# Kernel optimization log

Measured on AMD Instinct MI355X. Metric: run time of the kernel, lower is better.

## Reference

```python
import math
import jax, jax.numpy as jnp
from jax import lax


D_MODEL = 1024
BATCH = 4
SEQ = 4096
DEPTH = 1
DEC_BATCH = 4
DEC_SEQ = 8192

D_MIX = D_MODEL
D_HYENA = D_MIX // 2
D_RET = D_MIX - D_HYENA
HYENA_ORDER = 2
N_RET_HEADS = 4
RET_HEAD_DIM = D_RET // N_RET_HEADS
RET_CHUNK = 128
D_FF = 2816
FILT_EMB = 33
FILT_BANDS = (FILT_EMB - 1) // 2
FILT_HIDDEN = 64
ROPE_BASE = 10000.0
NORM_EPS = 1e-6
HYENA_TARGET = 1e-2
FAST_DECAY_PCT = 0.3
SLOW_DECAY_PCT = 1.5
D_IN = (HYENA_ORDER + 1) * D_HYENA + 4 * D_RET


def rmsnorm(x, g):
    xf = x.astype(jnp.float32)
    y = xf * lax.rsqrt(jnp.mean(xf * xf, axis=-1, keepdims=True) + NORM_EPS)
    return (y * g.astype(jnp.float32)).astype(x.dtype)


def swiglu(h, w1, w3, w2):
    return (jax.nn.silu(h @ w1) * (h @ w3)) @ w2


def short_conv(u, w, b):
    L = u.shape[1]
    up = jnp.pad(u, ((0, 0), (1, 1), (0, 0)))
    return up[:, :L] * w[0] + up[:, 1:L + 1] * w[1] + up[:, 2:] * w[2] + b


def hyena_filters(L, w1, b1, w2, b2, w3, b3, w4, freq):
    f32 = jnp.float32
    t = jnp.linspace(0.0, 1.0, L, dtype=f32)[:, None]
    w = 2.0 * math.pi * jnp.arange(L, dtype=f32)[:, None] / L
    fb = jnp.linspace(1e-4, FILT_BANDS - 1, FILT_BANDS, dtype=f32)[None, :]
    z = jnp.concatenate([t, jnp.cos(fb * w), -jnp.sin(fb * w)], axis=-1)
    fr = freq.astype(f32)
    h = jnp.sin(fr * (z @ w1.astype(f32) + b1.astype(f32)))
    h = jnp.sin(fr * (h @ w2.astype(f32) + b2.astype(f32)))
    h = jnp.sin(fr * (h @ w3.astype(f32) + b3.astype(f32)))
    h = h @ w4.astype(f32)
    min_decay = math.log(HYENA_TARGET) / SLOW_DECAY_PCT
    max_decay = math.log(HYENA_TARGET) / FAST_DECAY_PCT
    deltas = jnp.linspace(min_decay, max_decay, D_HYENA, dtype=f32)
    window = jnp.exp(-t * jnp.abs(deltas)[None, :])
    h = h.reshape(L, HYENA_ORDER, 2, D_HYENA) * window[:, None, None, :]
    h = h / jnp.sum(jnp.abs(h), axis=0, keepdims=True)
    return jnp.transpose(h, (1, 2, 0, 3))


def bidir_long_conv(z, hf, hb):
    L = z.shape[1]
    k = jnp.concatenate([hf, jnp.zeros((1, hf.shape[1]), hf.dtype), hb[1:][::-1]], axis=0)
    Z = jnp.fft.rfft(z, n=2 * L, axis=1)
    K = jnp.fft.rfft(k, n=2 * L, axis=0)
    return jnp.fft.irfft(Z * K[None], n=2 * L, axis=1)[:, :L]


def hyena_mixer(u, sw, sb, fw1, fb1, fw2, fb2, fw3, fb3, fw4, freq, bias):
    L = u.shape[1]
    u = short_conv(u, sw, sb).astype(jnp.float32)
    v = u[..., :D_HYENA]
    gates = (u[..., D_HYENA:2 * D_HYENA], u[..., 2 * D_HYENA:])
    hs = hyena_filters(L, fw1, fb1, fw2, fb2, fw3, fb3, fw4, freq)
    bias = bias.astype(jnp.float32)
    z = v
    for n in range(HYENA_ORDER):
        z = gates[n] * (bidir_long_conv(z, hs[n, 0], hs[n, 1]) + bias[n] * z)
    return z


def rotary(x):
    L, d = x.shape[2], x.shape[3]
    inv = 1.0 / (ROPE_BASE ** (jnp.arange(0, d, 2, dtype=jnp.float32) / d))
    ang = jnp.arange(L, dtype=jnp.float32)[:, None] * inv[None, :]
    c, s = jnp.cos(ang), jnp.sin(ang)
    x1, x2 = x[..., :d // 2], x[..., d // 2:]
    return jnp.concatenate([x1 * c - x2 * s, x1 * s + x2 * c], axis=-1)


def retention_one_dir(q, k, v, lg, inclusive):
    B, H, L, d = q.shape
    C = RET_CHUNK
    n = L // C
    idx = jnp.arange(C, dtype=jnp.float32)
    diff = idx[:, None] - idx[None, :]
    mask = (diff >= 0) if inclusive else (diff > 0)
    Dm = jnp.where(mask[None], jnp.exp(jnp.maximum(diff, 0.0)[None] * lg[:, None, None]), 0.0)
    qc = q.reshape(B, H, n, C, d)
    kc = k.reshape(B, H, n, C, d)
    vc = v.reshape(B, H, n, C, d)
    s = jnp.einsum('bhncd,bhnjd->bhncj', qc, kc) * Dm[None, :, None]
    intra = jnp.einsum('bhncj,bhnje->bhnce', s, vc)
    wk = jnp.exp((C - 1 - idx)[None, :] * lg[:, None])
    wq = jnp.exp((idx + 1)[None, :] * lg[:, None])
    gC = jnp.exp(C * lg)
    kw = kc * wk[None, :, None, :, None]
    xs = (jnp.moveaxis(kw, 2, 0), jnp.moveaxis(vc, 2, 0))

    def step(R, kv):
        kk, vv = kv
        Rn = R * gC[None, :, None, None] + jnp.einsum('bhcd,bhce->bhde', kk, vv)
        return Rn, R

    _, states = lax.scan(step, jnp.zeros((B, H, d, d), jnp.float32), xs)
    cross = jnp.einsum('bhncd,nbhde->bhnce', qc * wq[None, :, None, :, None], states)
    return (intra + cross).reshape(B, H, L, d)


def retention_mixer(u, lg_f, lg_b):
    B, L, _ = u.shape
    u = u.astype(jnp.float32)

    def heads(t):
        return t.reshape(B, L, N_RET_HEADS, RET_HEAD_DIM).transpose(0, 2, 1, 3)

    q = rotary(heads(u[..., :D_RET]))
    k = rotary(heads(u[..., D_RET:2 * D_RET])) * (RET_HEAD_DIM ** -0.5)
    v = heads(u[..., 2 * D_RET:3 * D_RET])
    g = u[..., 3 * D_RET:]
    lg_f = lg_f.astype(jnp.float32)
    lg_b = lg_b.astype(jnp.float32)
    o_f = retention_one_dir(q, k, v, lg_f, True)
    o_b = jnp.flip(retention_one_dir(jnp.flip(q, 2), jnp.flip(k, 2), jnp.flip(v, 2), lg_b, False), 2)
    o = o_f + o_b
    o = o * lax.rsqrt(jnp.mean(o * o, axis=-1, keepdims=True) + NORM_EPS)
    o = o.transpose(0, 2, 1, 3).reshape(B, L, D_RET)
    return jax.nn.silu(g) * o


def _layer(x, p):
    h = rmsnorm(x, p['ffn1_pre_g'])
    x = x + 0.5 * rmsnorm(swiglu(h, p['ffn1_w1'], p['ffn1_w3'], p['ffn1_w2']), p['ffn1_post_g'])
    h = rmsnorm(x, p['mix_pre_g'])
    u = h @ p['w_in']
    nh = (HYENA_ORDER + 1) * D_HYENA
    y_h = hyena_mixer(u[..., :nh], p['short_w'], p['short_b'], p['filt_w1'], p['filt_b1'],
                      p['filt_w2'], p['filt_b2'], p['filt_w3'], p['filt_b3'], p['filt_w4'],
                      p['filt_freq'], p['hyena_bias'])
    y_r = retention_mixer(u[..., nh:], p['ret_log_decay_f'], p['ret_log_decay_b'])
    y = jnp.concatenate([y_h, y_r], axis=-1).astype(x.dtype) @ p['w_out']
    x = x + rmsnorm(y, p['mix_post_g'])
    h = rmsnorm(x, p['ffn2_pre_g'])
    x = x + 0.5 * rmsnorm(swiglu(h, p['ffn2_w1'], p['ffn2_w3'], p['ffn2_w2']), p['ffn2_post_g'])
    return x


def setup_inputs(seed: int = 0) -> dict:
    key = jax.random.key(seed)
    ks = jax.random.split(key, 32)
    f32 = jnp.float32

    def nrm(k, shape, scale):
        return jax.random.normal(k, shape, f32) * scale

    def gain(k):
        return 1.0 + 0.02 * jax.random.normal(k, (DEPTH, D_MODEL), f32)

    base = jnp.log(1.0 - 2.0 ** (-5.0 - jnp.arange(N_RET_HEADS, dtype=f32)))
    return {
        'x_prompt': jax.random.normal(ks[0], (BATCH, SEQ, D_MODEL), f32),
        'x_sample': jax.random.normal(ks[1], (DEC_BATCH, DEC_SEQ, D_MODEL), f32),
        'ffn1_pre_g': gain(ks[2]),
        'ffn1_w1': nrm(ks[3], (DEPTH, D_MODEL, D_FF), D_MODEL ** -0.5),
        'ffn1_w3': nrm(ks[4], (DEPTH, D_MODEL, D_FF), D_MODEL ** -0.5),
        'ffn1_w2': nrm(ks[5], (DEPTH, D_FF, D_MODEL), D_FF ** -0.5),
        'ffn1_post_g': gain(ks[6]),
        'mix_pre_g': gain(ks[7]),
        'w_in': nrm(ks[8], (DEPTH, D_MODEL, D_IN), D_MODEL ** -0.5),
        'short_w': nrm(ks[9], (DEPTH, 3, (HYENA_ORDER + 1) * D_HYENA), 3 ** -0.5),
        'short_b': nrm(ks[10], (DEPTH, (HYENA_ORDER + 1) * D_HYENA), 0.02),
        'filt_w1': nrm(ks[11], (DEPTH, FILT_EMB, FILT_HIDDEN), FILT_EMB ** -0.5),
        'filt_b1': nrm(ks[12], (DEPTH, FILT_HIDDEN), 0.1),
        'filt_w2': nrm(ks[13], (DEPTH, FILT_HIDDEN, FILT_HIDDEN), FILT_HIDDEN ** -0.5),
        'filt_b2': nrm(ks[14], (DEPTH, FILT_HIDDEN), 0.1),
        'filt_w3': nrm(ks[15], (DEPTH, FILT_HIDDEN, FILT_HIDDEN), FILT_HIDDEN ** -0.5),
        'filt_b3': nrm(ks[16], (DEPTH, FILT_HIDDEN), 0.1),
        'filt_w4': nrm(ks[17], (DEPTH, FILT_HIDDEN, HYENA_ORDER * 2 * D_HYENA), FILT_HIDDEN ** -0.5),
        'filt_freq': 1.0 + 0.1 * jax.random.normal(ks[18], (DEPTH, FILT_HIDDEN), f32),
        'hyena_bias': nrm(ks[19], (DEPTH, HYENA_ORDER, D_HYENA), 0.1),
        'ret_log_decay_f': base[None, :] * (1.0 + 0.02 * jax.random.normal(ks[20], (DEPTH, N_RET_HEADS), f32)),
        'ret_log_decay_b': base[None, :] * (1.0 + 0.02 * jax.random.normal(ks[21], (DEPTH, N_RET_HEADS), f32)),
        'w_out': nrm(ks[22], (DEPTH, D_MIX, D_MODEL), D_MIX ** -0.5),
        'mix_post_g': gain(ks[23]),
        'ffn2_pre_g': gain(ks[24]),
        'ffn2_w1': nrm(ks[25], (DEPTH, D_MODEL, D_FF), D_MODEL ** -0.5),
        'ffn2_w3': nrm(ks[26], (DEPTH, D_MODEL, D_FF), D_MODEL ** -0.5),
        'ffn2_w2': nrm(ks[27], (DEPTH, D_FF, D_MODEL), D_FF ** -0.5),
        'ffn2_post_g': gain(ks[28]),
    }


def reference(x_prompt, x_sample, ffn1_pre_g, ffn1_w1, ffn1_w3, ffn1_w2, ffn1_post_g,
              mix_pre_g, w_in, short_w, short_b, filt_w1, filt_b1, filt_w2, filt_b2,
              filt_w3, filt_b3, filt_w4, filt_freq, hyena_bias, ret_log_decay_f,
              ret_log_decay_b, w_out, mix_post_g, ffn2_pre_g, ffn2_w1, ffn2_w3, ffn2_w2,
              ffn2_post_g):
    def run(x):
        for l in range(DEPTH):
            p = dict(ffn1_pre_g=ffn1_pre_g[l], ffn1_w1=ffn1_w1[l], ffn1_w3=ffn1_w3[l],
                     ffn1_w2=ffn1_w2[l], ffn1_post_g=ffn1_post_g[l], mix_pre_g=mix_pre_g[l],
                     w_in=w_in[l], short_w=short_w[l], short_b=short_b[l],
                     filt_w1=filt_w1[l], filt_b1=filt_b1[l], filt_w2=filt_w2[l],
                     filt_b2=filt_b2[l], filt_w3=filt_w3[l], filt_b3=filt_b3[l],
                     filt_w4=filt_w4[l], filt_freq=filt_freq[l], hyena_bias=hyena_bias[l],
                     ret_log_decay_f=ret_log_decay_f[l], ret_log_decay_b=ret_log_decay_b[l],
                     w_out=w_out[l], mix_post_g=mix_post_g[l], ffn2_pre_g=ffn2_pre_g[l],
                     ffn2_w1=ffn2_w1[l], ffn2_w3=ffn2_w3[l], ffn2_w2=ffn2_w2[l],
                     ffn2_post_g=ffn2_post_g[l])
            x = _layer(x, p)
        return x

    y_prompt = run(x_prompt)
    y_sample = run(x_sample)
    return (y_prompt, y_sample)
```

## Files before the change

kernel.hip:

```cpp
#include <hip/hip_runtime.h>
#include <hip/hip_fp16.h>
#include <hip/hip_cooperative_groups.h>
#include <cstdio>
namespace cg = cooperative_groups;

#define LAS __attribute__((address_space(3)))
typedef unsigned short bf16_t;
typedef short bf16x8 __attribute__((ext_vector_type(8)));
typedef float f32x4 __attribute__((ext_vector_type(4)));
typedef float v2f __attribute__((ext_vector_type(2)));
typedef unsigned u32x4 __attribute__((ext_vector_type(4)));
typedef unsigned u32x2 __attribute__((ext_vector_type(2)));

#ifndef EXTRA_SYNCS
#define EXTRA_SYNCS 0
#endif
#ifndef REP7
#define REP7 1
#endif
#ifndef REP5
#define REP5 1
#endif
#ifndef REP_TR
#define REP_TR 1
// ... 217 lines not shown
            const int head = 2 * (u.pn & 1) + (wc >> 1), dd0 = (wc & 1) * 32 + 8 * fq;
            f32x4 cb[4], s16[4], s128[4];
            { const v2f* rp = rot + (size_t)(row0 - rb) * 64 + dd0; const v2f* r16 = rot + (size_t)16 * 64 + dd0; const v2f* r128 = rot + (size_t)128 * 64 + dd0;
#pragma unroll
              for (int i = 0; i < 4; ++i) { cb[i] = *(const f32x4*)(rp + 2 * i); s16[i] = *(const f32x4*)(r16 + 2 * i); s128[i] = *(const f32x4*)(r128 + 2 * i); } }
#pragma unroll
            for (int ai = 0; ai < 2; ++ai) {
                f32x4 cur[4];
#pragma unroll
                for (int i = 0; i < 4; ++i) { cur[i] = cb[i];
                    if (ai == 1) { f32x4 t; t[0] = cb[i][0] * s128[i][0] - cb[i][1] * s128[i][1]; t[1] = cb[i][0] * s128[i][1] + cb[i][1] * s128[i][0];
                        t[2] = cb[i][2] * s128[i][2] - cb[i][3] * s128[i][3]; t[3] = cb[i][2] * s128[i][3] + cb[i][3] * s128[i][2]; cur[i] = t; } }
#pragma unroll
                for (int m = 0; m < 4; ++m) { const int row = row0 + ai * HALF + m * 16;
                    if (m > 0) {
#pragma unroll
                        for (int i = 0; i < 4; ++i) { f32x4 t; t[0] = cur[i][0] * s16[i][0] - cur[i][1] * s16[i][1]; t[1] = cur[i][0] * s16[i][1] + cur[i][1] * s16[i][0];
                            t[2] = cur[i][2] * s16[i][2] - cur[i][3] * s16[i][3]; t[3] = cur[i][2] * s16[i][3] + cur[i][3] * s16[i][2]; cur[i] = t; } }
                    float o1[8], o2[8];
#pragma unroll
                    for (int n = 0; n < 2; ++n)
#pragma unroll
                        for (int j = 0; j < 4; ++j) { const int k = n * 4 + j; const float c = cur[k >> 1][(k & 1) * 2], sn = cur[k >> 1][(k & 1) * 2 + 1];
                            const float x1 = acc[ai][0][m][n][j], x2 = acc[ai][1][m][n][j];
                            o1[k] = (x1 * c - x2 * sn) * sc; o2[k] = (x1 * sn + x2 * c) * sc; }
                    bf16_t* dst = O + (size_t)row * 512 + head * 128 + dd0;
                    u32x4 w; w.x = cvt_pk_bf16(o1[0], o1[1]); w.y = cvt_pk_bf16(o1[2], o1[3]); w.z = cvt_pk_bf16(o1[4], o1[5]); w.w = cvt_pk_bf16(o1[6], o1[7]);
                    *(u32x4*)dst = w;
                    w.x = cvt_pk_bf16(o2[0], o2[1]); w.y = cvt_pk_bf16(o2[2], o2[3]); w.z = cvt_pk_bf16(o2[4], o2[5]); w.w = cvt_pk_bf16(o2[6], o2[7]);
                    *(u32x4*)(dst + 64) = w; } }
        } else {
            const int col0 = (u.pn - 4) * BM + wc * 32 + 8 * fq;
#pragma unroll
            for (int ai = 0; ai < 2; ++ai)
#pragma unroll
                for (int m = 0; m < 4; ++m) { bf16_t* rowp = SG + (size_t)(row0 + ai * HALF + m * 16) * 512 + col0;
#pragma unroll
                    for (int bj = 0; bj < 2; ++bj) { const f32x4 v0 = acc[ai][bj][m][0], v1 = acc[ai][bj][m][1];
                        u32x4 w; w.x = cvt_pk_bf16(silu_f(v0[0]), silu_f(v0[1])); w.y = cvt_pk_bf16(silu_f(v0[2]), silu_f(v0[3]));
                        w.z = cvt_pk_bf16(silu_f(v1[0]), silu_f(v1[1])); w.w = cvt_pk_bf16(silu_f(v1[2]), silu_f(v1[3]));
                        *(u32x4*)(rowp + bj * HALF) = w; } }
        }
    }
};
}
#define FFT_HD __device__ __forceinline__

FFT_HD v2f cmul(v2f a, v2f b) {
    v2f t, r;
    asm("v_pk_mul_f32 %0, %1, %2 op_sel_hi:[0,1]" : "=v"(t) : "v"(a), "v"(b));
    asm("v_pk_fma_f32 %0, %1, %2, %3 op_sel:[1,1,0] op_sel_hi:[1,0,1] neg_lo:[1,0,0]" : "=v"(r) : "v"(a), "v"(b), "v"(t));
    return r;
}
FFT_HD constexpr int brev_c(int x, int bits) { int r = 0; for (int i = 0; i < bits; ++i) r |= ((x >> i) & 1) << (bits - 1 - i); return r; }
template <int R> struct Log2R { static constexpr int v = (R == 32) ? 5 : (R == 16) ? 4 : (R == 8) ? 3 : (R == 4) ? 2 : 1; };
FFT_HD constexpr float cos32c(int i) {
    switch (i & 15) {
        case 0: return 1.0f; case 1: return 0.98078528040323043f; case 2: return 0.92387953251128674f; case 3: return 0.83146961230254524f;
        case 4: return 0.70710678118654752f; case 5: return 0.55557023301960218f; case 6: return 0.38268343236508977f; case 7: return 0.19509032201612825f;
        case 8: return 0.0f; case 9: return -0.19509032201612825f; case 10: return -0.38268343236508977f; case 11: return -0.55557023301960218f;
        case 12: return -0.70710678118654752f; case 13: return -0.83146961230254524f; case 14: return -0.92387953251128674f; default: return -0.98078528040323043f;
    }
}
FFT_HD constexpr float sin32c(int i) {
    switch (i & 15) {
        case 0: return 0.0f; case 1: return 0.19509032201612825f; case 2: return 0.38268343236508977f; case 3: return 0.55557023301960218f;
        case 4: return 0.70710678118654752f; case 5: return 0.83146961230254524f; case 6: return 0.92387953251128674f; case 7: return 0.98078528040323043f;
        case 8: return 1.0f; case 9: return 0.98078528040323043f; case 10: return 0.92387953251128674f; case 11: return 0.83146961230254524f;
        case 12: return 0.70710678118654752f; case 13: return 0.55557023301960218f; case 14: return 0.38268343236508977f; default: return 0.19509032201612825f;
    }
}
template <int R, bool INV> FFT_HD void dftR(v2f (&v)[R]) {
#pragma unroll
    for (int half = R / 2; half >= 1; half >>= 1) {
#pragma unroll
        for (int i = 0; i < R; ++i) {
            if ((i & half) == 0) {
                const int j = i + half;
                const int p = (i & (half - 1)) * (16 / half);
                const v2f a = v[i], b = v[j];
                v[i] = a + b;
                const v2f d = a - b;
                if (p == 0) { v[j] = d; }
                else if (p == 8) { v2f r; if (INV) { r.x = -d.y; r.y = d.x; } else { r.x = d.y; r.y = -d.x; } v[j] = r; }
                else {
                    const float c = cos32c(p), s = sin32c(p);
                    const v2f dsw = __builtin_shufflevector(d, d, 1, 0);
                    v2f sv; sv.x = INV ? -s : s; sv.y = INV ? s : -s;
                    v[j] = d * c + dsw * sv;
                }
            }
        }
    }
}
template <int R> FFT_HD void tw_brev(v2f (&v)[R], v2f w) {
    v2f wk = w;
#pragma unroll
    for (int k = 1; k < R; ++k) { const int i = brev_c(k, Log2R<R>::v); v[i] = cmul(v[i], wk); wk = cmul(wk, w); }
}
template <int R> FFT_HD void tw_nat(v2f (&v)[R], v2f w) {
    v2f wk = w;
#pragma unroll
    for (int k = 1; k < R; ++k) { v[k] = cmul(v[k], wk); wk = cmul(wk, w); }
}
FFT_HD int opaque_i(int x) {
#if defined(__HIP_DEVICE_COMPILE__)
    asm volatile("" : "+v"(x));
#endif
    return x;
}
FFT_HD v2f unit_root(float frac2  , bool conj) {
    float s, c;
    sincospif(frac2, &s, &c);
    v2f w; w.x = c; w.y = conj ? s : -s; return w;
}

template <int N1_, int N2_, int N3_, int NT_> struct FftCfg {
    static constexpr int N1 = N1_, N2 = N2_, N3 = N3_, NT = NT_, N = N1_ * N2_ * N3_, S1 = N2_ * N3_;
    static constexpr int RS0 = S1 + S1 / 16;
    static constexpr int RS = RS0 + (((RS0 * 2) % 64 == 0) ? 16 : 0);
    static constexpr int PHYS = N1_ * RS;
    static constexpr int P2 = (N1_ * N3_) / NT_;
    static constexpr int P3 = (N1_ * N2_) / NT_;
};

template <class C, class BUF> FFT_HD void pass1_fwd(v2f (&v)[32], int lt, BUF buf) {
    static_assert(C::N1 == 32 && C::S1 == C::NT, "cfg");
    dftR<32, false>(v);
    tw_brev<32>(v, unit_root(2.0f * (float)opaque_i(lt) / (float)C::N, false));
#pragma unroll
    for (int k = 0; k < 32; ++k) buf[lt + (lt >> 4) + k * C::RS] = v[brev_c(k, 5)];
}
template <class C, bool INV, class BUF> FFT_HD void pass2(int lt, BUF buf) {
#pragma unroll 1
    for (int q = 0; q < C::P2; ++q) {
        const int d = lt + q * C::NT, k1 = d / C::N3, n3 = d % C::N3, base = k1 * C::RS + n3;
        v2f v[C::N2];
#pragma unroll
        for (int j = 0; j < C::N2; ++j) v[j] = buf[base + j * 17];
        const v2f w = unit_root(2.0f * (float)opaque_i(n3) / (float)(C::N2 * C::N3), INV);
        if (!INV) { dftR<C::N2, false>(v); tw_brev<C::N2>(v, w); }
        else      { tw_nat<C::N2>(v, w); dftR<C::N2, true>(v); }
#pragma unroll
        for (int k = 0; k < C::N2; ++k) buf[base + k * 17] = v[brev_c(k, Log2R<C::N2>::v)];
    }
}
template <class C, class BUF> FFT_HD void pass3_filter(int lt, BUF buf, unsigned* ks, float bias) {
    static_assert(C::N3 == 16, "cfg");
#pragma unroll
    for (int q = 0; q < C::P3; ++q) {
        const int dd = lt + q * C::NT, base = (dd / C::N2) * C::RS + (dd % C::N2) * 17;
        v2f v[16];
#pragma unroll
        for (int j = 0; j < 16; ++j) v[j] = buf[base + j];
        dftR<16, false>(v);
#pragma unroll
        for (int k = 0; k < 16; ++k) { const v2f x = v[brev_c(k, 4)]; const __half2 hh = __floats2half2_rn(x.x + bias, x.y);
            ks[(q * 16 + k) * C::NT + lt] = __builtin_bit_cast(unsigned, hh); }
    }
}
template <class C, class BUF> FFT_HD void pass3_fused(int lt, BUF buf, const unsigned* ks) {
#pragma unroll
    for (int q = 0; q < C::P3; ++q) {
        const int dd = lt + q * C::NT, base = (dd / C::N2) * C::RS + (dd % C::N2) * 17;
        v2f v[16], u[16];
        unsigned kw[16];
#pragma unroll
        for (int k = 0; k < 16; ++k) kw[k] = ks[(q * 16 + k) * C::NT + lt];
#pragma unroll
        for (int j = 0; j < 16; ++j) v[j] = buf[base + j];
        dftR<16, false>(v);
#pragma unroll
        for (int k = 0; k < 16; ++k) { const float2 kf = __half22float2(__builtin_bit_cast(__half2, kw[k])); v2f kk; kk.x = kf.x; kk.y = kf.y; u[k] = cmul(v[brev_c(k, 4)], kk); }
        dftR<16, true>(u);
#pragma unroll
        for (int n = 0; n < 16; ++n) buf[base + n] = u[brev_c(n, 4)];
    }
}
template <class C, class BUF> FFT_HD void pass1_inv(v2f (&v)[32], int lt, BUF buf) {
#pragma unroll
    for (int k = 0; k < 32; ++k) v[k] = buf[lt + (lt >> 4) + k * C::RS];
    tw_nat<32>(v, unit_root(2.0f * (float)opaque_i(lt) / (float)C::N, true));
    dftR<32, true>(v);
}

__device__ __forceinline__ int perm_qk(int x) { const int head = x >> 7, d = x & 127; return (head >> 1) * 256 + (d >> 6) * 128 + (head & 1) * 64 + (d & 63); }

__device__ void transpose_strip(const float* __restrict__ src, int srcN, int k0, int n0, bf16_t* dst, int dstld, int job, LAS float* tile) {
    const int tid = opaque_i(threadIdx.x);
    {
        const int nn = tid & 255, kb = tid >> 8;
        float r[32];
#pragma unroll
        for (int i = 0; i < 32; ++i) r[i] = src[(size_t)(k0 + kb + 2 * i) * srcN + n0 + nn];
#pragma unroll
        for (int i = 0; i < 32; ++i) tile[(kb + 2 * i) * 257 + nn] = r[i];
    }
    __syncthreads();
    const int nn = tid >> 1, kh = (tid & 1) * 32, n = n0 + nn;
    int row = n;
    if (job == 0) row = (n >> 7) * 256 + (n & 127);
    else if (job == 1) row = (n >> 7) * 256 + 128 + (n & 127);
    else if (job == 3) {
        if (n < 1536) row = n;
        else if (n < 2048) row = 2048 + perm_qk(n - 1536);
        else if (n < 2560) row = 2560 + perm_qk(n - 2048);
        else if (n < 3072) row = 1536 + (n - 2560);
        else row = 3072 + (n - 3072);
    }
    bf16_t* dp = dst + (size_t)row * dstld + k0 + kh;
#pragma unroll
    for (int q = 0; q < 4; ++q) { const int kk = kh + q * 8;
        u32x4 w;
        w.x = pack_bf(tile[(kk + 0) * 257 + nn], tile[(kk + 1) * 257 + nn]); w.y = pack_bf(tile[(kk + 2) * 257 + nn], tile[(kk + 3) * 257 + nn]);
        w.z = pack_bf(tile[(kk + 4) * 257 + nn], tile[(kk + 5) * 257 + nn]); w.w = pack_bf(tile[(kk + 6) * 257 + nn], tile[(kk + 7) * 257 + nn]);
        *(u32x4*)(dp + q * 8) = w; }
    __syncthreads();
}

__device__ void phase0_transposes(const Params& p, LAS float* tile) {
    for (int t = blockIdx.x; t < 1344 * REP_TR; t += gridDim.x) {
        int r = t % 1344;
        if (r < 176) { transpose_strip(p.in[3], 2816, (r / 11) * 64, (r % 11) * 256, (bf16_t*)(p.ws + OFF_WUP1), 1024, 0, tile); continue; } r -= 176;
        if (r < 176) { transpose_strip(p.in[4], 2816, (r / 11) * 64, (r % 11) * 256, (bf16_t*)(p.ws + OFF_WUP1), 1024, 1, tile); continue; } r -= 176;
        if (r < 176) { transpose_strip(p.in[5], 1024, (r / 4) * 64, (r % 4) * 256, (bf16_t*)(p.ws + OFF_WDN1), 2816, 2, tile); continue; } r -= 176;
        if (r < 224) { transpose_strip(p.in[8], 3584, (r / 14) * 64, (r % 14) * 256, (bf16_t*)(p.ws + OFF_WIN), 1024, 3, tile); continue; } r -= 224;
        if (r < 64) { transpose_strip(p.in[22], 1024, (r / 4) * 64, (r % 4) * 256, (bf16_t*)(p.ws + OFF_WOUT), 1024, 2, tile); continue; } r -= 64;
        if (r < 176) { transpose_strip(p.in[25], 2816, (r / 11) * 64, (r % 11) * 256, (bf16_t*)(p.ws + OFF_WUP2), 1024, 0, tile); continue; } r -= 176;
        if (r < 176) { transpose_strip(p.in[26], 2816, (r / 11) * 64, (r % 11) * 256, (bf16_t*)(p.ws + OFF_WUP2), 1024, 1, tile); continue; } r -= 176;
        transpose_strip(p.in[27], 1024, (r / 4) * 64, (r % 4) * 256, (bf16_t*)(p.ws + OFF_WDN2), 2816, 2, tile);
    }
}

__device__ void phase0_rot(const Params& p) {
    v2f* rot = (v2f*)(p.ws + OFF_ROT);
    for (int i = blockIdx.x * 512 + threadIdx.x; i < 8192 * 64; i += gridDim.x * 512) {
        const int pos = i >> 6, f = i & 63;
        const float inv = 1.0f / powf(10000.0f, (float)(2 * f) / 128.0f);
        const float ang = (float)pos * inv;
        float s, c; sincosf(ang, &s, &c);
        v2f cs; cs.x = c; cs.y = s;
        rot[i] = cs;
    }
}

__device__ __forceinline__ const float* x_row(const Params& p, int r) { return r < T_P ? p.in[0] + (size_t)r * 1024 : p.in[1] + (size_t)(r - T_P) * 1024; }
__device__ __forceinline__ void load_bf_row(const char* base, int lane, float (&v)[16]) {
#pragma unroll
    for (int i = 0; i < 4; ++i) { const u32x2 w = *(const u32x2*)(base + (lane * 4 + 256 * i) * 2); v[4 * i] = bflo(w.x); v[4 * i + 1] = bfhi(w.x); v[4 * i + 2] = bflo(w.y); v[4 * i + 3] = bfhi(w.y); }
}
__device__ __forceinline__ void store_bf_row(char* base, int lane, const float (&v)[16]) {
#pragma unroll
    for (int i = 0; i < 4; ++i) { u32x2 w; w.x = pack_bf(v[4 * i], v[4 * i + 1]); w.y = pack_bf(v[4 * i + 2], v[4 * i + 3]); *(u32x2*)(base + (lane * 4 + 256 * i) * 2) = w; }
}
__device__ __forceinline__ void load_f_row(const float* base, int lane, float (&v)[16]) {
#pragma unroll
    for (int i = 0; i < 4; ++i) { const f32x4 w = *(const f32x4*)(base + lane * 4 + 256 * i); v[4 * i] = w[0]; v[4 * i + 1] = w[1]; v[4 * i + 2] = w[2]; v[4 * i + 3] = w[3]; }
}
__device__ __forceinline__ float row_rs(const float (&v)[16]) { float ss = 0.f;
#pragma unroll
    for (int i = 0; i < 16; ++i) ss += v[i] * v[i];
    ss = wave_sum(ss); return rsqrtf(ss * (1.0f / 1024.0f) + 1e-6f); }

__device__ void row_phase(const Params& p, int mode, const float* g0p, const float* g1p, int rep = 1) {
    const int lane = threadIdx.x & 63, gw = blockIdx.x * 8 + (threadIdx.x >> 6), nw = gridDim.x * 8;
    float g0[16], g1[16];
    load_f_row(g0p, lane, g0);
    if (g1p) load_f_row(g1p, lane, g1);
    for (int rr = gw; rr < T_ALL * rep; rr += nw) {
        const int r = rr % T_ALL;
        char* slot = (char*)p.out + (size_t)r * 4096;
        float x[16]; load_f_row(x_row(p, r), lane, x);
        if (mode == 0) {
            const float rs = row_rs(x); float h[16];
#pragma unroll
            for (int i = 0; i < 16; ++i) h[i] = x[i] * rs * g0[i];
            store_bf_row(slot + 2048, lane, h);
        } else {
            float f[16]; load_bf_row(slot + 2048, lane, f);
            const float rs = row_rs(f);
            float d[16];
            if (mode >= 2) load_bf_row(slot, lane, d);
            const float sc = (mode == 2) ? 1.0f : 0.5f;
            if (mode == 3) {
#pragma unroll
                for (int i = 0; i < 4; ++i) { f32x4 w;
#pragma unroll
                    for (int j = 0; j < 4; ++j) w[j] = x[4 * i + j] + d[4 * i + j] + sc * f[4 * i + j] * rs * g0[4 * i + j];
                    *(f32x4*)(slot + (lane * 4 + 256 * i) * 4) = w; }
            } else {
                float xn[16];
#pragma unroll
                for (int i = 0; i < 16; ++i) { float b = sc * f[i] * rs * g0[i]; if (mode == 2) b += d[i]; d[i] = b; xn[i] = x[i] + b; }
                store_bf_row(slot, lane, d);
                const float rs2 = row_rs(xn); float h[16];
#pragma unroll
                for (int i = 0; i < 16; ++i) h[i] = xn[i] * rs2 * g1[i];
                store_bf_row(slot + 2048, lane, h);
            }
        }
    }
}

__device__ void filter_unit(const Params& p, int unit, LAS unsigned char* lds) {
    const int Lsel = unit >= 64 ? 1 : 0, L = Lsel ? 8192 : 4096, t0 = (Lsel ? unit - 64 : unit) * 64;
    LAS float* zs = (LAS float*)lds;
    LAS float* hA = zs + 64 * 33;
    LAS float* hB = hA + 64 * 65;
    LAS float* Ws = hB + 64 * 65;
    LAS bf16_t* h3b = (LAS bf16_t*)(Ws + 64 * 64);
    LAS bf16_t* w4t = h3b + 64 * 72;
    const int tid = threadIdx.x;
    const float* W1 = p.in[11]; const float* B1 = p.in[12]; const float* W2 = p.in[13]; const float* B2 = p.in[14];
    const float* W3 = p.in[15]; const float* B3 = p.in[16]; const float* W4 = p.in[17]; const float* FR = p.in[18];
    __syncthreads();
    if (tid < 64) {
        const int t = t0 + tid;
        zs[tid * 33] = (float)t / (float)(L - 1);
        const float w = 6.283185307179586f * (float)t / (float)L;
#pragma unroll 1
        for (int b = 0; b < 16; ++b) { const float fb = 1e-4f + (float)b * ((15.0f - 1e-4f) / 15.0f); const float a = fb * w; float s, c; sincosf(a, &s, &c);
            zs[tid * 33 + 1 + b] = c; zs[tid * 33 + 17 + b] = -s; }
    }
    for (int i = tid; i < 33 * 64; i += 512) Ws[i] = W1[i];
    __syncthreads();
    const int t = tid & 63, kg = tid >> 6;
#pragma unroll 1
    for (int layer = 0; layer < 3; ++layer) {
        const LAS float* hin = layer == 0 ? zs : (layer == 1 ? hA : hB);
        LAS float* hout = layer == 1 ? hB : hA;
        const int istr = layer == 0 ? 33 : 65, nin = layer == 0 ? 33 : 64;
        const float* Bp = layer == 0 ? B1 : (layer == 1 ? B2 : B3);
        float a[8];
#pragma unroll
        for (int i = 0; i < 8; ++i) a[i] = Bp[kg * 8 + i];
#pragma unroll 4
        for (int j = 0; j < nin; ++j) { const float hv = hin[t * istr + j];
            const f32x4 w0 = *(const LAS f32x4*)(Ws + j * 64 + kg * 8), w1 = *(const LAS f32x4*)(Ws + j * 64 + kg * 8 + 4);
            a[0] += hv * w0[0]; a[1] += hv * w0[1]; a[2] += hv * w0[2]; a[3] += hv * w0[3]; a[4] += hv * w1[0]; a[5] += hv * w1[1]; a[6] += hv * w1[2]; a[7] += hv * w1[3]; }
        __syncthreads();
        const float* Wn = layer == 0 ? W2 : W3;
        if (layer < 2) for (int i = tid; i < 64 * 64; i += 512) Ws[i] = Wn[i];
#pragma unroll
        for (int i = 0; i < 8; ++i) { const float hv = sinf(FR[kg * 8 + i] * a[i]); if (layer < 2) hout[t * 65 + kg * 8 + i] = hv; else h3b[t * 72 + kg * 8 + i] = f2bf(hv); }
        __syncthreads();
    }
    const int wid = tid >> 6, lane = tid & 63, lr = lane & 15, lq = lane >> 4;
    bf16x8 afr[4][2];
#pragma unroll
    for (int mt = 0; mt < 4; ++mt)
#pragma unroll
        for (int ks = 0; ks < 2; ++ks) afr[mt][ks] = *(const LAS bf16x8*)(h3b + (16 * mt + lr) * 72 + 32 * ks + lq * 8);
    __half* hraw = (__half*)(p.ws + OFF_HRAW) + (Lsel ? (size_t)2048 * 4096 : (size_t)0);
#pragma unroll 1
    for (int quarter = 0; quarter < 4; ++quarter) {
#pragma unroll 4
        for (int i = 0; i < 64; ++i) { const int k = i, col = tid;
            w4t[col * 68 + k] = f2bf(W4[(size_t)k * 2048 + quarter * 512 + col]); }
        __syncthreads();
        f32x4 acc[4][4];
#pragma unroll
        for (int mt = 0; mt < 4; ++mt)
#pragma unroll
            for (int nt = 0; nt < 4; ++nt) acc[mt][nt] = (f32x4){0.f, 0.f, 0.f, 0.f};
#pragma unroll
        for (int nt = 0; nt < 4; ++nt)
#pragma unroll
            for (int ks = 0; ks < 2; ++ks) { const LAS bf16_t* bp = w4t + (64 * wid + 16 * nt + lr) * 68 + 32 * ks + lq * 8;
                const u32x2 b0 = *(const LAS u32x2*)bp, b1 = *(const LAS u32x2*)(bp + 4);
                u32x4 bw; bw.x = b0.x; bw.y = b0.y; bw.z = b1.x; bw.w = b1.y;
                const bf16x8 bfr = __builtin_bit_cast(bf16x8, bw);
#pragma unroll
                for (int mt = 0; mt < 4; ++mt) acc[mt][nt] = __builtin_amdgcn_mfma_f32_16x16x32_bf16(afr[mt][ks], bfr, acc[mt][nt], 0, 0, 0); }
#pragma unroll
        for (int nt = 0; nt < 4; ++nt) { const int col = quarter * 512 + 64 * wid + 16 * nt + lr, c = col & 511;
            const float ad = 3.0701134573253944f + (float)c * ((15.350567286626972f - 3.0701134573253944f) / 511.0f);
#pragma unroll
            for (int mt = 0; mt < 4; ++mt) { const int tt = t0 + 16 * mt + lq * 4;
                __half2 h01 = __floats2half2_rn(acc[mt][nt][0] * expf(-((float)(tt + 0) / (float)(L - 1)) * ad), acc[mt][nt][1] * expf(-((float)(tt + 1) / (float)(L - 1)) * ad));
                __half2 h23 = __floats2half2_rn(acc[mt][nt][2] * expf(-((float)(tt + 2) / (float)(L - 1)) * ad), acc[mt][nt][3] * expf(-((float)(tt + 3) / (float)(L - 1)) * ad));
                u32x2 w; w.x = __builtin_bit_cast(unsigned, h01); w.y = __builtin_bit_cast(unsigned, h23);
                *(u32x2*)(hraw + (size_t)col * L + tt) = w; } }
        __syncthreads();
// ... 349 lines not shown
__device__ __forceinline__ XcdBarrier xcd_barrier_post(unsigned* bar, volatile LAS unsigned* st) {
    XcdBarrier b; b.bar = bar; b.x = xb_xcc_id(); b.st = st;
    if (threadIdx.x == 0) (void)xb_add(&bar[XB_XCNT(b.x)], 1u);
    return b;
}
__device__ __forceinline__ void xcd_barrier_complete(unsigned* bar, unsigned x, unsigned& nloc, unsigned& nx) {
    const unsigned G = gridDim.x * gridDim.y * gridDim.z;
    unsigned sum, cnt, mine, sp = 0u;
    for (;;) {
        sum = 0u; cnt = 0u; mine = 0u;
#pragma unroll
        for (unsigned j = 0; j < 16; ++j) { const unsigned c = xb_ld(&bar[XB_XCNT(j)]); sum += c; cnt += (c > 0u) ? 1u : 0u; mine = (j == x) ? c : mine; }
        if (sum == G) break;
        __builtin_amdgcn_s_sleep(1);
        if ((++sp & 255u) == 0u) { if (xb_ld(&bar[XB_TMO])) break; if (sp > XB_SPIN_CAP) { atomicAdd(&bar[XB_TMO], 1u); break; } }
    }
    nloc = mine > 0u ? mine : 1u; nx = cnt > 0u ? cnt : 1u;
}

__device__ __forceinline__ void xcd_barrier(const XcdBarrier& b) {
    asm volatile("s_waitcnt vmcnt(0)" ::: "memory");
    __syncthreads();
    if (threadIdx.x == 0) {
        unsigned* bar = b.bar;
        __builtin_amdgcn_s_waitcnt(0);
        unsigned nloc = b.st[0], nx = b.st[1];
        if (nloc == 0u) { xcd_barrier_complete(bar, b.x, nloc, nx); b.st[0] = nloc; b.st[1] = nx; }
        const unsigned old = xb_add(&bar[XB_XSUB(b.x)], 1u);
        const unsigned gen = old / nloc;
        if (old + 1u == (gen + 1u) * nloc) {
            __builtin_amdgcn_fence(__ATOMIC_RELEASE, "agent");
            asm volatile("s_waitcnt vmcnt(0)" ::: "memory");
            const unsigned og = xb_add(&bar[XB_TOP], 1u);
            const unsigned tg = og / nx;
            if (og + 1u == (tg + 1u) * nx) xb_add(&bar[XB_TOPGEN], 1u);
            else XB_SPIN(xb_ld(&bar[XB_TOPGEN]) == tg, bar);
            __builtin_amdgcn_fence(__ATOMIC_ACQUIRE, "agent");
            xb_add(&bar[XB_XGEN(b.x)], 1u);
            asm volatile("s_waitcnt vmcnt(0)" ::: "memory");
        } else {
            XB_SPIN(xb_ld(&bar[XB_XGEN(b.x)]) == gen, bar);
            __builtin_amdgcn_fence(__ATOMIC_ACQUIRE, "agent");
            asm volatile("s_waitcnt vmcnt(0)" ::: "memory");
        }
    }
    __syncthreads();
}


__device__ __attribute__((noinline)) void xcd_barrier_call(unsigned* bar, unsigned x, volatile LAS unsigned* st) { XcdBarrier b; b.bar = bar; b.x = x; b.st = st; xcd_barrier(b); }

typedef FftCfg<32, 32, 16, 512> CfgBig;
typedef FftCfg<32, 16, 16, 256> CfgSmall;

#define PHASE_SYNC() do { if (ph_hi - ph_lo > 1) xcd_barrier_call(xb.bar, xb.x, xb.st); } while (0)
#ifndef HY_REP
#define HY_REP 1
#endif
#ifndef DUP_MASK
#define DUP_MASK 0
#endif
#ifndef PHASE_MASK
#define PHASE_MASK 0x1fff
#endif
#define RUN(ph) (((PHASE_MASK >> (ph)) & 1) && ph_lo <= (ph) && (ph) < ph_hi)

__global__ void __launch_bounds__(512, 2) hybrid_forward(Params p) {
    cg::grid_group grid = cg::this_grid();
    extern __shared__ __attribute__((aligned(16))) unsigned char smem[];
    LAS unsigned char* lds = (LAS unsigned char*)smem;
    const int ph_lo = p.ph_lo, ph_hi = p.ph_hi;
    const int tid = threadIdx.x;
    bf16_t* slotB = (bf16_t*)((char*)p.out + 2048);
    pg8::StaticOrder S;
    volatile LAS unsigned* xb_words = (volatile LAS unsigned*)(lds + SMEM_BYTES);
    if (tid < 4) xb_words[tid] = 0u;
    __syncthreads();
    XcdBarrier xb = xcd_barrier_post((unsigned*)(p.ws + OFF_BAR), xb_words);

    if (RUN(0)) { auto phf = [&]() {
        phase0_transposes(p, (LAS float*)lds);
        phase0_rot(p);
        for (int u = blockIdx.x; u < 192 * REP_FILT; u += gridDim.x) filter_unit(p, u % 192, lds);
        row_phase(p, 0, p.in[2], nullptr, REP_ROW0);
    }; phf(); if ((DUP_MASK >> 0) & 1) phf(); }
    if (ph_lo < 1 && ph_hi > 1) grid.sync();
    if (RUN(1)) { auto phf = [&]() {
        pg8::Gemm g{slotB, (const bf16_t*)(p.ws + OFF_WUP1), T_ALL, 5632, 1024, 2048, 1024, 1 << 30, 0l};
        S.init(g.M, g.N, gridDim.x, blockIdx.x);
        pg8::gemm_phase(lds, g, S, pg8::EpiSwiglu{(bf16_t*)(p.ws + OFF_G), 2816});
    }; phf(); if ((DUP_MASK >> 1) & 1) phf(); }
    if (ph_lo < 2 && ph_hi > 2) PHASE_SYNC();
    if (RUN(2)) { auto phf = [&]() {
        pg8::Gemm g{(const bf16_t*)(p.ws + OFF_G), (const bf16_t*)(p.ws + OFF_WDN1), T_ALL, 1024, 2816, 2816, 2816, 1 << 30, 0l};
        S.init(g.M, g.N, gridDim.x, blockIdx.x);
        pg8::gemm_phase(lds, g, S, pg8::EpiBf16{slotB, 2048});
    }; phf(); if ((DUP_MASK >> 2) & 1) phf(); }
    if (ph_lo < 3 && ph_hi > 3) { PHASE_SYNC();
#pragma unroll 1
        for (int rep = 0; rep < EXTRA_SYNCS; ++rep) xcd_barrier_call(xb.bar, xb.x, xb.st); }
    if (RUN(3)) { auto phf = [&]() { row_phase(p, 1, p.in[6], p.in[7]); }; phf(); if ((DUP_MASK >> 3) & 1) phf(); }
    if (ph_lo < 4 && ph_hi > 4) PHASE_SYNC();
    if (RUN(4)) { auto phf = [&]() {
        {
            pg8::Gemm g{(const bf16_t*)(p.ws + OFF_WIN), slotB, 2048, T_ALL, 1024, 1024, 2048, 1 << 30, 0l};
            S.init(g.M, g.N, gridDim.x, blockIdx.x);
            pg8::gemm_phase(lds, g, S, pg8::EpiCT{(bf16_t*)(p.ws + OFF_CT)});
        }
        {
            pg8::Gemm g{slotB, (const bf16_t*)(p.ws + OFF_WIN) + (size_t)2048 * 1024, T_ALL, 1536, 1024, 2048, 1024, 1 << 30, 0l};
            S.init(g.M, g.N, gridDim.x, (blockIdx.x + gridDim.x / 2) % gridDim.x);
            pg8::gemm_phase(lds, g, S, pg8::EpiQKG{(bf16_t*)(p.ws + OFF_Q), (bf16_t*)(p.ws + OFF_K), (bf16_t*)(p.ws + OFF_SG), (const v2f*)(p.ws + OFF_ROT)});
        }
    }; phf(); if ((DUP_MASK >> 4) & 1) phf(); }
    if (ph_lo < 5 && ph_hi > 5) PHASE_SYNC();
    if (RUN(5)) { auto phf = [&]() { for (int u = blockIdx.x; u < 1536 * REP5; u += gridDim.x) ret_state_unit(p, u % 1536, lds); }; phf(); if ((DUP_MASK >> 5) & 1) phf(); }
    if (ph_lo < 6 && ph_hi > 6) PHASE_SYNC();
    int rep6 = 0;
    if (RUN(6)) { auto phf = [&]() {
        if (rep6++ == 0) ret_scan(p);
        LAS v2f* buf = (LAS v2f*)lds; LAS float* red = (LAS float*)(lds + FFT_BYTES); LAS unsigned short* stg = (LAS unsigned short*)(lds + FFT_BYTES + 1024);
        unsigned* zscr = (unsigned*)(p.ws + WS_END) + (size_t)blockIdx.x * 16384;
        unsigned* kscr = (unsigned*)(p.ws + OFF_WUP1) + (size_t)blockIdx.x * 16384;
        for (int u = blockIdx.x; u < 512 * HY_REP; u += gridDim.x) hyena_channel<CfgBig>(p, buf, red, stg, kscr, zscr, tid, 1, u & 511, u >= 512 * (HY_REP - 1));
        for (int u = blockIdx.x; u < 256 * HY_REP; u += gridDim.x) { const int hb = tid >> 8; hyena_channel<CfgSmall>(p, buf + hb * CfgSmall::PHYS, red + hb * 32, stg + hb * 4096, kscr + hb * 8192, zscr + hb * 8192, tid & 255, 0, (u & 255) * 2 + hb, u >= 256 * (HY_REP - 1)); }
    }; phf(); if ((DUP_MASK >> 6) & 1) phf(); }
    if (ph_lo < 7 && ph_hi > 7) PHASE_SYNC();
    if (RUN(7)) { auto phf = [&]() { for (int u = blockIdx.x; u < 1536 * REP7; u += gridDim.x) ret_out_unit(p, u % 1536, lds, u >= 1536 * (REP7 - 1));
        for (int u = blockIdx.x; u < 1536; u += gridDim.x) yh_transpose_tile(p, u, (LAS bf16_t*)lds); }; phf(); if ((DUP_MASK >> 7) & 1) phf(); }
    if (ph_lo < 8 && ph_hi > 8) PHASE_SYNC();
    if (RUN(8)) { auto phf = [&]() {
        pg8::Gemm g{(const bf16_t*)(p.ws + OFF_KT), (const bf16_t*)(p.ws + OFF_WOUT), T_ALL, 1024, 1024, 512, 1024, 8, (long)OFF_Q - (long)OFF_KT - 8 * 128};
        S.init(g.M, g.N, gridDim.x, blockIdx.x);
        pg8::gemm_phase(lds, g, S, pg8::EpiBf16{slotB, 2048});
    }; phf(); if ((DUP_MASK >> 8) & 1) phf(); }
    if (ph_lo < 9 && ph_hi > 9) PHASE_SYNC();
    if (RUN(9)) { auto phf = [&]() { row_phase(p, 2, p.in[23], p.in[24]); }; phf(); if ((DUP_MASK >> 9) & 1) phf(); }
    if (ph_lo < 10 && ph_hi > 10) PHASE_SYNC();
    if (RUN(10)) { auto phf = [&]() {
        pg8::Gemm g{slotB, (const bf16_t*)(p.ws + OFF_WUP2), T_ALL, 5632, 1024, 2048, 1024, 1 << 30, 0l};
        S.init(g.M, g.N, gridDim.x, blockIdx.x);
        pg8::gemm_phase(lds, g, S, pg8::EpiSwiglu{(bf16_t*)(p.ws + OFF_G), 2816});
    }; phf(); if ((DUP_MASK >> 10) & 1) phf(); }
    if (ph_lo < 11 && ph_hi > 11) PHASE_SYNC();
    if (RUN(11)) { auto phf = [&]() {
        pg8::Gemm g{(const bf16_t*)(p.ws + OFF_G), (const bf16_t*)(p.ws + OFF_WDN2), T_ALL, 1024, 2816, 2816, 2816, 1 << 30, 0l};
        S.init(g.M, g.N, gridDim.x, blockIdx.x);
        pg8::gemm_phase(lds, g, S, pg8::EpiBf16{slotB, 2048});
    }; phf(); if ((DUP_MASK >> 11) & 1) phf(); }
    if (ph_lo < 12 && ph_hi > 12) PHASE_SYNC();
    if (RUN(12)) { auto phf = [&]() { row_phase(p, 3, p.in[28], nullptr); }; phf(); if ((DUP_MASK >> 12) & 1) phf(); }
}

#ifndef MULTI_LAUNCH
#define MULTI_LAUNCH 0
#endif
extern "C" void kernel_launch(void* const* d_in, const int* in_sizes, int n_in, void* d_out, int out_size, void* d_ws, size_t ws_size, hipStream_t stream) {
    static int grid_blocks = 0;
    if (!grid_blocks) {
        hipFuncSetAttribute((const void*)hybrid_forward, hipFuncAttributeMaxDynamicSharedMemorySize, SMEM_BYTES + 16);
        int dev = 0, cus = 0, per_cu = 0;
        hipGetDevice(&dev);
        hipDeviceGetAttribute(&cus, hipDeviceAttributeMultiprocessorCount, dev);
        hipOccupancyMaxActiveBlocksPerMultiprocessor(&per_cu, hybrid_forward, 512, SMEM_BYTES + 16);
        grid_blocks = cus * per_cu;
        if (grid_blocks <= 0 || grid_blocks > 256) grid_blocks = 256;
    }
    Params p{};
    for (int i = 0; i < 29; ++i) p.in[i] = (const float*)d_in[i];
    p.out = (float*)d_out; p.ws = (char*)d_ws;
#if MULTI_LAUNCH
    for (int ph = 0; ph < 13; ++ph) { p.ph_lo = ph; p.ph_hi = ph + 1; hipLaunchKernelGGL(hybrid_forward, dim3(256), dim3(512), 0, stream, p); }
#else
    p.ph_lo = 0; p.ph_hi = 13;
    hipMemsetAsync((char*)d_ws + OFF_BAR, 0, XCD_BAR_WORDS * 4, stream);
    void* args[] = {&p};
    hipError_t e = hipLaunchCooperativeKernel((void*)hybrid_forward, dim3(grid_blocks), dim3(512), args, SMEM_BYTES + 16, stream);
    if (e != hipSuccess) fprintf(stderr, "cooperative launch failed: %s\n", hipGetErrorString(e));
#endif
}
```

Before: 2.918 ms.

## Shrink weight-transpose tiles, template row phases with two rows per wave, simplify FFT butterfly

The phase-0 weight transposes now use 64x64 tiles, one per iteration, in place of 64x256 strips. This gives four times as many smaller work units to spread across blocks, with one 16-byte store per thread. The row-normalisation phases are templated on mode and process two rows per wave per iteration so more loads are in flight. The FFT butterfly drops its special case for the quarter-turn twiddle and writes the complex rotation out by hand. That may add a few multiplies on the p==8 path and raises register pressure in the row phases.

```diff
diff --git a/kernel.hip b/kernel.hip
--- a/kernel.hip
+++ b/kernel.hip
@@ -323,12 +323,12 @@
                 v[i] = a + b;
                 const v2f d = a - b;
                 if (p == 0) { v[j] = d; }
-                else if (p == 8) { v2f r; if (INV) { r.x = -d.y; r.y = d.x; } else { r.x = d.y; r.y = -d.x; } v[j] = r; }
                 else {
                     const float c = cos32c(p), s = sin32c(p);
-                    const v2f dsw = __builtin_shufflevector(d, d, 1, 0);
-                    v2f sv; sv.x = INV ? -s : s; sv.y = INV ? s : -s;
-                    v[j] = d * c + dsw * sv;
+                    v2f r;
+                    if (INV) { r.x = d.x * c - d.y * s; r.y = d.x * s + d.y * c; }
+                    else     { r.x = d.x * c + d.y * s; r.y = d.y * c - d.x * s; }
+                    v[j] = r;
                 }
             }
         }
@@ -427,19 +427,16 @@
 
 __device__ __forceinline__ int perm_qk(int x) { const int head = x >> 7, d = x & 127; return (head >> 1) * 256 + (d >> 6) * 128 + (head & 1) * 64 + (d & 63); }
 
-__device__ void transpose_strip(const float* __restrict__ src, int srcN, int k0, int n0, bf16_t* dst, int dstld, int job, LAS float* tile) {
-    const int tid = opaque_i(threadIdx.x);
-    {
-        const int nn = tid & 255, kb = tid >> 8;
-        float r[32];
-#pragma unroll
-        for (int i = 0; i < 32; ++i) r[i] = src[(size_t)(k0 + kb + 2 * i) * srcN + n0 + nn];
-#pragma unroll
-        for (int i = 0; i < 32; ++i) tile[(kb + 2 * i) * 257 + nn] = r[i];
-    }
-    __syncthreads();
-    const int nn = tid >> 1, kh = (tid & 1) * 32, n = n0 + nn;
-    int row = n;
+__device__ void transpose_tile(const float* __restrict__ src, int srcN, int k0, int n0, bf16_t* dst, int dstld, int job, LAS float* tile) {
+    const int tid = threadIdx.x;
+#pragma unroll
+    for (int i = 0; i < 8; ++i) { const int kk = (tid >> 6) + i * 8, nn = tid & 63; tile[kk * 65 + nn] = src[(size_t)(k0 + kk) * srcN + n0 + nn]; }
+    __syncthreads();
+    const int nn = tid >> 3, kk8 = (tid & 7) * 8, n = n0 + nn;
+    u32x4 w;
+    w.x = pack_bf(tile[(kk8 + 0) * 65 + nn], tile[(kk8 + 1) * 65 + nn]); w.y = pack_bf(tile[(kk8 + 2) * 65 + nn], tile[(kk8 + 3) * 65 + nn]);
+    w.z = pack_bf(tile[(kk8 + 4) * 65 + nn], tile[(kk8 + 5) * 65 + nn]); w.w = pack_bf(tile[(kk8 + 6) * 65 + nn], tile[(kk8 + 7) * 65 + nn]);
+    int row = n, row2 = -1;
     if (job == 0) row = (n >> 7) * 256 + (n & 127);
     else if (job == 1) row = (n >> 7) * 256 + 128 + (n & 127);
     else if (job == 3) {
@@ -449,27 +446,22 @@
         else if (n < 3072) row = 1536 + (n - 2560);
         else row = 3072 + (n - 3072);
     }
-    bf16_t* dp = dst + (size_t)row * dstld + k0 + kh;
-#pragma unroll
-    for (int q = 0; q < 4; ++q) { const int kk = kh + q * 8;
-        u32x4 w;
-        w.x = pack_bf(tile[(kk + 0) * 257 + nn], tile[(kk + 1) * 257 + nn]); w.y = pack_bf(tile[(kk + 2) * 257 + nn], tile[(kk + 3) * 257 + nn]);
-        w.z = pack_bf(tile[(kk + 4) * 257 + nn], tile[(kk + 5) * 257 + nn]); w.w = pack_bf(tile[(kk + 6) * 257 + nn], tile[(kk + 7) * 257 + nn]);
-        *(u32x4*)(dp + q * 8) = w; }
+    *(u32x4*)(dst + (size_t)row * dstld + k0 + kk8) = w;
+    if (row2 >= 0) *(u32x4*)(dst + (size_t)row2 * dstld + k0 + kk8) = w;
     __syncthreads();
 }
 
 __device__ void phase0_transposes(const Params& p, LAS float* tile) {
-    for (int t = blockIdx.x; t < 1344 * REP_TR; t += gridDim.x) {
-        int r = t % 1344;
-        if (r < 176) { transpose_strip(p.in[3], 2816, (r / 11) * 64, (r % 11) * 256, (bf16_t*)(p.ws + OFF_WUP1), 1024, 0, tile); continue; } r -= 176;
-        if (r < 176) { transpose_strip(p.in[4], 2816, (r / 11) * 64, (r % 11) * 256, (bf16_t*)(p.ws + OFF_WUP1), 1024, 1, tile); continue; } r -= 176;
-        if (r < 176) { transpose_strip(p.in[5], 1024, (r / 4) * 64, (r % 4) * 256, (bf16_t*)(p.ws + OFF_WDN1), 2816, 2, tile); continue; } r -= 176;
-        if (r < 224) { transpose_strip(p.in[8], 3584, (r / 14) * 64, (r % 14) * 256, (bf16_t*)(p.ws + OFF_WIN), 1024, 3, tile); continue; } r -= 224;
-        if (r < 64) { transpose_strip(p.in[22], 1024, (r / 4) * 64, (r % 4) * 256, (bf16_t*)(p.ws + OFF_WOUT), 1024, 2, tile); continue; } r -= 64;
-        if (r < 176) { transpose_strip(p.in[25], 2816, (r / 11) * 64, (r % 11) * 256, (bf16_t*)(p.ws + OFF_WUP2), 1024, 0, tile); continue; } r -= 176;
-        if (r < 176) { transpose_strip(p.in[26], 2816, (r / 11) * 64, (r % 11) * 256, (bf16_t*)(p.ws + OFF_WUP2), 1024, 1, tile); continue; } r -= 176;
-        transpose_strip(p.in[27], 1024, (r / 4) * 64, (r % 4) * 256, (bf16_t*)(p.ws + OFF_WDN2), 2816, 2, tile);
+    for (int t = blockIdx.x; t < 5376 * REP_TR; t += gridDim.x) {
+        int r = t % 5376;
+        if (r < 704) { transpose_tile(p.in[3], 2816, (r / 44) * 64, (r % 44) * 64, (bf16_t*)(p.ws + OFF_WUP1), 1024, 0, tile); continue; } r -= 704;
+        if (r < 704) { transpose_tile(p.in[4], 2816, (r / 44) * 64, (r % 44) * 64, (bf16_t*)(p.ws + OFF_WUP1), 1024, 1, tile); continue; } r -= 704;
+        if (r < 704) { transpose_tile(p.in[5], 1024, (r / 16) * 64, (r % 16) * 64, (bf16_t*)(p.ws + OFF_WDN1), 2816, 2, tile); continue; } r -= 704;
+        if (r < 896) { transpose_tile(p.in[8], 3584, (r / 56) * 64, (r % 56) * 64, (bf16_t*)(p.ws + OFF_WIN), 1024, 3, tile); continue; } r -= 896;
+        if (r < 256) { transpose_tile(p.in[22], 1024, (r / 16) * 64, (r % 16) * 64, (bf16_t*)(p.ws + OFF_WOUT), 1024, 2, tile); continue; } r -= 256;
+        if (r < 704) { transpose_tile(p.in[25], 2816, (r / 44) * 64, (r % 44) * 64, (bf16_t*)(p.ws + OFF_WUP2), 1024, 0, tile); continue; } r -= 704;
+        if (r < 704) { transpose_tile(p.in[26], 2816, (r / 44) * 64, (r % 44) * 64, (bf16_t*)(p.ws + OFF_WUP2), 1024, 1, tile); continue; } r -= 704;
+        transpose_tile(p.in[27], 1024, (r / 16) * 64, (r % 16) * 64, (bf16_t*)(p.ws + OFF_WDN2), 2816, 2, tile);
     }
 }
 
@@ -503,43 +495,51 @@
     for (int i = 0; i < 16; ++i) ss += v[i] * v[i];
     ss = wave_sum(ss); return rsqrtf(ss * (1.0f / 1024.0f) + 1e-6f); }
 
-__device__ void row_phase(const Params& p, int mode, const float* g0p, const float* g1p, int rep = 1) {
+template <int mode>
+__device__ __forceinline__ void row_finish(char* slot, int lane, float (&x)[16], float (&f)[16], float (&d)[16], const float (&g0)[16], const float (&g1)[16]) {
+    if (mode == 0) {
+        const float rs = row_rs(x); float h[16];
+#pragma unroll
+        for (int i = 0; i < 16; ++i) h[i] = x[i] * rs * g0[i];
+        store_bf_row(slot + 2048, lane, h);
+    } else {
+        const float rs = row_rs(f);
+        const float sc = (mode == 2) ? 1.0f : 0.5f;
+        if (mode == 3) {
+#pragma unroll
+            for (int i = 0; i < 4; ++i) { f32x4 w;
+#pragma unroll
+                for (int j = 0; j < 4; ++j) w[j] = x[4 * i + j] + d[4 * i + j] + sc * f[4 * i + j] * rs * g0[4 * i + j];
+                *(f32x4*)(slot + (lane * 4 + 256 * i) * 4) = w; }
+        } else {
+            float xn[16];
+#pragma unroll
+            for (int i = 0; i < 16; ++i) { float bb = sc * f[i] * rs * g0[i]; if (mode == 2) bb += d[i]; d[i] = bb; xn[i] = x[i] + bb; }
+            store_bf_row(slot, lane, d);
+            const float rs2 = row_rs(xn); float h[16];
+#pragma unroll
+            for (int i = 0; i < 16; ++i) h[i] = xn[i] * rs2 * g1[i];
+            store_bf_row(slot + 2048, lane, h);
+        }
+    }
+}
+template <int mode>
+__device__ void row_phase(const Params& p, const float* g0p, const float* g1p, int rep = 1) {
     const int lane = threadIdx.x & 63, gw = blockIdx.x * 8 + (threadIdx.x >> 6), nw = gridDim.x * 8;
     float g0[16], g1[16];
     load_f_row(g0p, lane, g0);
-    if (g1p) load_f_row(g1p, lane, g1);
-    for (int rr = gw; rr < T_ALL * rep; rr += nw) {
-        const int r = rr % T_ALL;
-        char* slot = (char*)p.out + (size_t)r * 4096;
-        float x[16]; load_f_row(x_row(p, r), lane, x);
-        if (mode == 0) {
-            const float rs = row_rs(x); float h[16];
-#pragma unroll
-            for (int i = 0; i < 16; ++i) h[i] = x[i] * rs * g0[i];
-            store_bf_row(slot + 2048, lane, h);
-        } else {
-            float f[16]; load_bf_row(slot + 2048, lane, f);
-            const float rs = row_rs(f);
-            float d[16];
-            if (mode >= 2) load_bf_row(slot, lane, d);
-            const float sc = (mode == 2) ? 1.0f : 0.5f;
-            if (mode == 3) {
-#pragma unroll
-                for (int i = 0; i < 4; ++i) { f32x4 w;
-#pragma unroll
-                    for (int j = 0; j < 4; ++j) w[j] = x[4 * i + j] + d[4 * i + j] + sc * f[4 * i + j] * rs * g0[4 * i + j];
-                    *(f32x4*)(slot + (lane * 4 + 256 * i) * 4) = w; }
-            } else {
-                float xn[16];
-#pragma unroll
-                for (int i = 0; i < 16; ++i) { float b = sc * f[i] * rs * g0[i]; if (mode == 2) b += d[i]; d[i] = b; xn[i] = x[i] + b; }
-                store_bf_row(slot, lane, d);
-                const float rs2 = row_rs(xn); float h[16];
-#pragma unroll
-                for (int i = 0; i < 16; ++i) h[i] = xn[i] * rs2 * g1[i];
-                store_bf_row(slot + 2048, lane, h);
-            }
-        }
+    if (g1p) load_f_row(g1p, lane, g1); else load_f_row(g0p, lane, g1);
+    const int total = T_ALL * rep;
+    for (int rr = gw; rr < total; rr += 2 * nw) {
+        const bool two = rr + nw < total;
+        const int r0 = rr % T_ALL, r1 = two ? (rr + nw) % T_ALL : r0;
+        char* slot0 = (char*)p.out + (size_t)r0 * 4096; char* slot1 = (char*)p.out + (size_t)r1 * 4096;
+        float x0[16], f0[16], d0[16], x1[16], f1[16], d1[16];
+        load_f_row(x_row(p, r0), lane, x0); load_f_row(x_row(p, r1), lane, x1);
+        if (mode >= 1) { load_bf_row(slot0 + 2048, lane, f0); load_bf_row(slot1 + 2048, lane, f1); }
+        if (mode >= 2) { load_bf_row(slot0, lane, d0); load_bf_row(slot1, lane, d1); }
+        row_finish<mode>(slot0, lane, x0, f0, d0, g0, g1);
+        if (two) row_finish<mode>(slot1, lane, x1, f1, d1, g0, g1);
     }
 }
 
@@ -1055,7 +1055,7 @@
         phase0_transposes(p, (LAS float*)lds);
         phase0_rot(p);
         for (int u = blockIdx.x; u < 192 * REP_FILT; u += gridDim.x) filter_unit(p, u % 192, lds);
-        row_phase(p, 0, p.in[2], nullptr, REP_ROW0);
+        row_phase<0>(p, p.in[2], nullptr, REP_ROW0);
     }; phf(); if ((DUP_MASK >> 0) & 1) phf(); }
     if (ph_lo < 1 && ph_hi > 1) grid.sync();
     if (RUN(1)) { auto phf = [&]() {
@@ -1072,7 +1072,7 @@
     if (ph_lo < 3 && ph_hi > 3) { PHASE_SYNC();
 #pragma unroll 1
         for (int rep = 0; rep < EXTRA_SYNCS; ++rep) xcd_barrier_call(xb.bar, xb.x, xb.st); }
-    if (RUN(3)) { auto phf = [&]() { row_phase(p, 1, p.in[6], p.in[7]); }; phf(); if ((DUP_MASK >> 3) & 1) phf(); }
+    if (RUN(3)) { auto phf = [&]() { row_phase<1>(p, p.in[6], p.in[7]); }; phf(); if ((DUP_MASK >> 3) & 1) phf(); }
     if (ph_lo < 4 && ph_hi > 4) PHASE_SYNC();
     if (RUN(4)) { auto phf = [&]() {
         {
@@ -1108,7 +1108,7 @@
         pg8::gemm_phase(lds, g, S, pg8::EpiBf16{slotB, 2048});
     }; phf(); if ((DUP_MASK >> 8) & 1) phf(); }
     if (ph_lo < 9 && ph_hi > 9) PHASE_SYNC();
-    if (RUN(9)) { auto phf = [&]() { row_phase(p, 2, p.in[23], p.in[24]); }; phf(); if ((DUP_MASK >> 9) & 1) phf(); }
+    if (RUN(9)) { auto phf = [&]() { row_phase<2>(p, p.in[23], p.in[24]); }; phf(); if ((DUP_MASK >> 9) & 1) phf(); }
     if (ph_lo < 10 && ph_hi > 10) PHASE_SYNC();
     if (RUN(10)) { auto phf = [&]() {
         pg8::Gemm g{slotB, (const bf16_t*)(p.ws + OFF_WUP2), T_ALL, 5632, 1024, 2048, 1024, 1 << 30, 0l};
@@ -1122,7 +1122,7 @@
         pg8::gemm_phase(lds, g, S, pg8::EpiBf16{slotB, 2048});
     }; phf(); if ((DUP_MASK >> 11) & 1) phf(); }
     if (ph_lo < 12 && ph_hi > 12) PHASE_SYNC();
-    if (RUN(12)) { auto phf = [&]() { row_phase(p, 3, p.in[28], nullptr); }; phf(); if ((DUP_MASK >> 12) & 1) phf(); }
+    if (RUN(12)) { auto phf = [&]() { row_phase<3>(p, p.in[28], nullptr); }; phf(); if ((DUP_MASK >> 12) & 1) phf(); }
 }
 
 #ifndef MULTI_LAUNCH
```

Result: no change. 2.899 ms (-0.7%).
